# Performance work log

Hardware: AMD Instinct MI355X
Metric: run time of the kernel (lower is better)

Reference implementation:

```python
"""Hybrid autoregressive decoder trunk: 4 post-norm (DeepNorm) layers.

Each layer: macaron half-step SwiGLU FFN -> token mixing -> macaron half-step SwiGLU FFN,
with x <- LayerNorm(alpha * x + sublayer(x)) around every sub-layer.
Even layers: one combined input projection feeding two parallel head groups,
  (A) DSA-style sparse attention (lightweight indexer, top-k key selection, gathered keys) and
  (B) differential attention (two softmax maps per head, learned lambda);
  head outputs are concatenated into one output projection.
Odd layers: Conformer convolution module (pointwise+GLU, causal depthwise conv width 31,
  LayerNorm over channels, swish, pointwise).
A T5-style learned relative-position bias (32 log-spaced buckets per head, one table shared
by all layers) is added to the softmax logits of mixers A and B.

Input  x: (BATCH, SEQ, D_MODEL) float32
Output  : (BATCH, SEQ, D_MODEL)
"""
import math
import jax, jax.numpy as jnp
from jax import lax
import numpy as np

D_MODEL = 1024
BATCH = 2
SEQ = 8192
DEPTH = 4

HA = 8
DA = 64
HI = 8
DI = 64
TOPK_MAX = 256
HB = 4
DB = 64
CONV_W = 31
D_FF = 2816
NUM_BUCKETS = 32
MAX_DISTANCE = 128
QBLK = 128
ALPHA = (2 * DEPTH) ** 0.25
BETA = (8 * DEPTH) ** -0.25
LN_EPS = 1e-5
SPLITS = (HA * DA, HA * DA, HA * DA, HI * DI, DI, HI, HB * 2 * DB, HB * 2 * DB, HB * 2 * DB)
P_MIX = sum(SPLITS)


def layer_norm(x, g, b):
    xf = x.astype(jnp.float32)
    mu = jnp.mean(xf, axis=-1, keepdims=True)
    var = jnp.mean(jnp.square(xf - mu), axis=-1, keepdims=True)
    y = (xf - mu) * lax.rsqrt(var + LN_EPS)
    return (y * g.astype(jnp.float32) + b.astype(jnp.float32)).astype(x.dtype)


def rms_norm(x, g):
    xf = x.astype(jnp.float32)
    y = xf * lax.rsqrt(jnp.mean(jnp.square(xf), axis=-1, keepdims=True) + LN_EPS)
    return (y * g.astype(jnp.float32)).astype(x.dtype)


def swiglu_ffn(x, w_in, w_out):
    a, u = jnp.split(x @ w_in, 2, axis=-1)
    return (jax.nn.silu(a) * u) @ w_out


def t5_bucket(n):
    n = jnp.maximum(n, 0)
    max_exact = NUM_BUCKETS // 2
    nf = jnp.maximum(n, 1).astype(jnp.float32)
    large = max_exact + (jnp.log(nf / max_exact) / math.log(MAX_DISTANCE / max_exact)
                         * (NUM_BUCKETS - max_exact)).astype(jnp.int32)
    large = jnp.minimum(large, NUM_BUCKETS - 1)
    return jnp.where(n < max_exact, n, large)


def dsa_attention(q, k, v, iq, ik, iw, rel_bias):
    B, S = q.shape[0], q.shape[1]
    top_k = min(TOPK_MAX, S // 4)
    n_blocks = S // QBLK
    key_pos = jnp.arange(S)

    def block(i):
        t0 = i * QBLK
        qb = lax.dynamic_slice_in_dim(q, t0, QBLK, axis=1)
        iqb = lax.dynamic_slice_in_dim(iq, t0, QBLK, axis=1)
        iwb = lax.dynamic_slice_in_dim(iw, t0, QBLK, axis=1)
        qpos = t0 + jnp.arange(QBLK)
        causal = key_pos[None, :] <= qpos[:, None]
        idx_logits = jnp.einsum('bqhd,bsd->bqhs', iqb, ik) * (DI ** -0.5)
        score = jnp.einsum('bqh,bqhs->bqs', iwb, jax.nn.relu(idx_logits))
        score = jnp.where(causal[None], score.astype(jnp.float32), -jnp.inf)
        _, sel = lax.top_k(score, top_k)
        valid = sel <= qpos[None, :, None]
        k_sel = jax.vmap(lambda kk, ss: kk[ss])(k, sel)
        v_sel = jax.vmap(lambda vv, ss: vv[ss])(v, sel)
        logits = jnp.einsum('bqhd,bqkhd->bhqk', qb, k_sel).astype(jnp.float32) * (DA ** -0.5)
        bias = rel_bias[t5_bucket(qpos[None, :, None] - sel)]
        logits = logits + jnp.transpose(bias, (0, 3, 1, 2)).astype(jnp.float32)
        logits = jnp.where(valid[:, None], logits, -jnp.inf)
        p = jax.nn.softmax(logits, axis=-1).astype(v.dtype)
        return jnp.einsum('bhqk,bqkhd->bqhd', p, v_sel)

    out = lax.map(block, jnp.arange(n_blocks))
    return jnp.transpose(out, (1, 0, 2, 3, 4)).reshape(B, S, HA, DA)


def diff_attention(q, k, v, lam_full, rel_bias):
    B, S = q.shape[0], q.shape[1]
    n_blocks = S // QBLK
    key_pos = jnp.arange(S)

    def block(i):
        t0 = i * QBLK
        qb = lax.dynamic_slice_in_dim(q, t0, QBLK, axis=1)
        qpos = t0 + jnp.arange(QBLK)
        causal = key_pos[None, :] <= qpos[:, None]
        logits = jnp.einsum('bqhmd,bshmd->bhmqs', qb, k).astype(jnp.float32) * (DB ** -0.5)
        bias = rel_bias[t5_bucket(qpos[:, None] - key_pos[None, :])]
        logits = logits + jnp.transpose(bias, (2, 0, 1))[None, :, None].astype(jnp.float32)
        logits = jnp.where(causal[None, None, None], logits, -jnp.inf)
        p = jax.nn.softmax(logits, axis=-1)
        attn = (p[:, :, 0] - lam_full * p[:, :, 1]).astype(v.dtype)
        return jnp.einsum('bhqs,bshe->bqhe', attn, v)

    out = lax.map(block, jnp.arange(n_blocks))
    return jnp.transpose(out, (1, 0, 2, 3, 4)).reshape(B, S, HB, 2 * DB)


def attention_mixer(x, w_in, ik_g, ik_b, lam, subln_g, w_out, rel_bias, layer_idx):
    B, S, _ = x.shape
    h = x @ w_in
    qa, ka, va, iq, ik, iw, qb, kb, vb = jnp.split(h, np.cumsum(SPLITS)[:-1].tolist(), axis=-1)
    ik = layer_norm(ik, ik_g, ik_b)
    iw = iw * (HI ** -0.5)
    o_a = dsa_attention(qa.reshape(B, S, HA, DA), ka.reshape(B, S, HA, DA), va.reshape(B, S, HA, DA),
                        iq.reshape(B, S, HI, DI), ik, iw, rel_bias[:, :HA])
    lam_init = 0.8 - 0.6 * math.exp(-0.3 * layer_idx)
    lamf = lam.astype(jnp.float32)
    lam_full = jnp.exp(jnp.sum(lamf[0] * lamf[1])) - jnp.exp(jnp.sum(lamf[2] * lamf[3])) + lam_init
    o_b = diff_attention(qb.reshape(B, S, HB, 2, DB), kb.reshape(B, S, HB, 2, DB),
                         vb.reshape(B, S, HB, 2 * DB), lam_full, rel_bias[:, HA:])
    o_b = rms_norm(o_b, subln_g) * (1.0 - lam_init)
    o = jnp.concatenate([o_a.reshape(B, S, HA * DA), o_b.reshape(B, S, HB * 2 * DB)], axis=-1)
    return o @ w_out


def conv_module(x, w_in, dw, dw_b, g, b, w_out):
    h = x @ w_in
    a, gate = jnp.split(h, 2, axis=-1)
    h = a * jax.nn.sigmoid(gate)
    h = lax.conv_general_dilated(h, dw[:, None, :].astype(h.dtype), window_strides=(1,),
                                 padding=[(CONV_W - 1, 0)],
                                 dimension_numbers=('NWC', 'WIO', 'NWC'),
                                 feature_group_count=D_MODEL) + dw_b
    h = jax.nn.silu(layer_norm(h, g, b))
    return h @ w_out


def setup_inputs(seed: int = 0) -> dict:
    key = jax.random.key(seed)
    ks = jax.random.split(key, 24)
    n_even = (DEPTH + 1) // 2
    n_odd = DEPTH // 2
    D = D_MODEL
    f32 = jnp.float32
    nrm = lambda k, shape, s: (jax.random.normal(k, shape, f32) * s)
    return {
        "x": nrm(ks[0], (BATCH, SEQ, D), 1.0),
        "ffn_in": nrm(ks[1], (DEPTH, 2, D, 2 * D_FF), D ** -0.5),
        "ffn_out": nrm(ks[2], (DEPTH, 2, D_FF, D), BETA * D_FF ** -0.5),
        "ln_g": 1.0 + nrm(ks[3], (DEPTH, 3, D), 0.02),
        "ln_b": nrm(ks[4], (DEPTH, 3, D), 0.02),
        "rel_bias": nrm(ks[5], (NUM_BUCKETS, HA + HB), 0.5),
        "mix_w_in": nrm(ks[6], (n_even, D, P_MIX), D ** -0.5),
        "idx_k_g": 1.0 + nrm(ks[7], (n_even, DI), 0.02),
        "idx_k_b": nrm(ks[8], (n_even, DI), 0.02),
        "diff_lambda": nrm(ks[9], (n_even, 4, DB), 0.1),
        "diff_subln_g": 1.0 + nrm(ks[10], (n_even, 2 * DB), 0.02),
        "mix_w_out": nrm(ks[11], (n_even, D, D), BETA * D ** -0.5),
        "conv_w_in": nrm(ks[12], (n_odd, D, 2 * D), D ** -0.5),
        "conv_dw": nrm(ks[13], (n_odd, CONV_W, D), CONV_W ** -0.5),
        "conv_dw_b": nrm(ks[14], (n_odd, D), 0.02),
        "conv_ln_g": 1.0 + nrm(ks[15], (n_odd, D), 0.02),
        "conv_ln_b": nrm(ks[16], (n_odd, D), 0.02),
        "conv_w_out": nrm(ks[17], (n_odd, D, D), BETA * D ** -0.5),
    }


def reference(x, ffn_in, ffn_out, ln_g, ln_b, rel_bias, mix_w_in, idx_k_g, idx_k_b,
              diff_lambda, diff_subln_g, mix_w_out, conv_w_in, conv_dw, conv_dw_b,
              conv_ln_g, conv_ln_b, conv_w_out):
    for l in range(DEPTH):
        j = l // 2
        x = layer_norm(ALPHA * x + 0.5 * swiglu_ffn(x, ffn_in[l, 0], ffn_out[l, 0]), ln_g[l, 0], ln_b[l, 0])
        if l % 2 == 0:
            m = attention_mixer(x, mix_w_in[j], idx_k_g[j], idx_k_b[j], diff_lambda[j],
                                diff_subln_g[j], mix_w_out[j], rel_bias, l)
        else:
            m = conv_module(x, conv_w_in[j], conv_dw[j], conv_dw_b[j], conv_ln_g[j],
                            conv_ln_b[j], conv_w_out[j])
        x = layer_norm(ALPHA * x + m, ln_g[l, 1], ln_b[l, 1])
        x = layer_norm(ALPHA * x + 0.5 * swiglu_ffn(x, ffn_in[l, 1], ffn_out[l, 1]), ln_g[l, 2], ln_b[l, 2])
    return x
```

## Files before the change

kernel.hip:

```cpp
#include <hip/hip_runtime.h>
#include <hip/hip_cooperative_groups.h>
#include <cstdio>
#include <cstdint>
#include <cmath>
namespace cg = cooperative_groups;
namespace pg8 {
#define PG8_LAS __attribute__((address_space(3)))
typedef unsigned short bf16_t;
typedef short bf16x8 __attribute__((ext_vector_type(8)));
typedef float f32x4 __attribute__((ext_vector_type(4)));
typedef unsigned u32x4 __attribute__((ext_vector_type(4)));
constexpr int BM = 256, BK = 64, HALF = 128, HTB = HALF * BK * 2  , STAGE_BYTES = 8 * HTB, NXCD = 8, WGM = 8;

__host__ __device__ __forceinline__ int lds_byte(int r, int c) { const int st = (r >> 4) * 2 + (c >> 5), rr = r & 15, cc = c & 31, ob = rr * 64 + cc * 2; return st * 1024 + (ob ^ (((ob >> 9) & 1) << 5)); }
__host__ __device__ __forceinline__ void stage_rc(int b, int& R, int& C) { const int st = b / 1024, sb = b % 1024, swz = sb ^ (((sb >> 9) & 1) << 5); R = (st >> 1) * 16 + swz / 64; C = (st & 1) * 32 + (swz % 64) / 2; }
__host__ __device__ __forceinline__ int perm32(int rho) { const int n = rho >> 4, i = rho & 15; return 8 * (i >> 2) + 4 * n + (i & 3); }

struct Unit { int pm, pn; };
struct Gemm { const bf16_t* A; const bf16_t* Bt; int M, N, K; };

struct StaticOrder {
    int nM, nN, nwg, G, c;
    __host__ __device__ void init(int M, int N, int G_, int c_) { nM = M / BM; nN = N / BM; nwg = nM * nN; G = G_; c = c_; }
    __host__ __device__ bool next(int i, Unit& u) const {
// ... 121 lines not shown
            const char* a1 = cA + (size_t)(t + 1) * kstep;
            const char* a2 = last ? nA : cA + (size_t)(t + 2) * kstep; const char* b2 = last ? nB : cB + (size_t)(t + 2) * kstep;
            const char* a3 = a2 + kstep; const char* b3 = b2 + kstep;
            if (last && has_next) S.a_ready(nxt);
            if constexpr (SP2) {
            PG8_LDB(B0, 0, 0); PG8_LDB(B1, 0, 1); PG8_SCHED; PG8_LDA(At, 0, 0); PG8_STAGE(PG8_SA(1, 1), a1 + hstep, voffA);
            PG8_WAIT_V(8); PG8_WAIT_L(0); PG8_BAR; PG8_MMA(0, 0, At, B0); PG8_MMA(0, 1, At, B1); PG8_BAR; PG8_SCHED;
            PG8_LDA(At, 0, 1); PG8_STAGE(PG8_SB(0, 0), b2, voffB); PG8_STAGE(PG8_SB(0, 1), b2 + hstep, voffB); PG8_STAGE(PG8_SA(0, 0), a2, voffA);
            PG8_WAIT_V(8); PG8_WAIT_L(0); PG8_BAR; PG8_MMA(1, 0, At, B0); PG8_MMA(1, 1, At, B1); PG8_BAR; PG8_SCHED;
            PG8_LDB(B0, 1, 0); PG8_LDB(B1, 1, 1); PG8_SCHED; PG8_LDA(At, 1, 0); PG8_STAGE(PG8_SA(0, 1), a2 + hstep, voffA);
            PG8_WAIT_V(8); PG8_WAIT_L(0); PG8_BAR; PG8_MMA(0, 0, At, B0); PG8_MMA(0, 1, At, B1); PG8_BAR; PG8_SCHED;
            PG8_LDA(At, 1, 1); PG8_STAGE(PG8_SB(1, 0), b3, voffB); PG8_STAGE(PG8_SB(1, 1), b3 + hstep, voffB); PG8_STAGE(PG8_SA(1, 0), a3, voffA);
            PG8_WAIT_V(8); PG8_WAIT_L(0); PG8_BAR; PG8_MMA(1, 0, At, B0); PG8_MMA(1, 1, At, B1); PG8_BAR; PG8_SCHED;
            } else {
            PG8_LDB(B0, 0, 0); PG8_SCHED; PG8_LDA(At, 0, 0); PG8_STAGE(PG8_SA(1, 1), a1 + hstep, voffA);
            PG8_WAIT_L(8); PG8_BAR; PG8_WAIT_L(0); PG8_MMA(0, 0, At, B0); PG8_BAR; PG8_SCHED;
            PG8_LDB(B1, 0, 1); PG8_STAGE(PG8_SB(0, 0), b2, voffB);
            PG8_BAR; PG8_WAIT_L(0); PG8_MMA(0, 1, At, B1); PG8_BAR;
            PG8_LDA(At, 0, 1); PG8_STAGE(PG8_SA(0, 0), a2, voffA);
            PG8_BAR; PG8_WAIT_L(0); PG8_MMA(1, 0, At, B0); PG8_BAR; PG8_SCHED;
            PG8_STAGE(PG8_SB(0, 1), b2 + hstep, voffB);
            PG8_WAIT_V(6); PG8_BAR; PG8_MMA(1, 1, At, B1); PG8_BAR;
            PG8_LDB(B0, 1, 0); PG8_SCHED; PG8_LDA(At, 1, 0); PG8_STAGE(PG8_SA(0, 1), a2 + hstep, voffA);
            PG8_WAIT_L(8); PG8_BAR; PG8_WAIT_L(0); PG8_MMA(0, 0, At, B0); PG8_BAR; PG8_SCHED;
            PG8_LDB(B1, 1, 1); PG8_STAGE(PG8_SB(1, 0), b3, voffB);
            PG8_BAR; PG8_WAIT_L(0); PG8_MMA(0, 1, At, B1); PG8_BAR;
            PG8_LDA(At, 1, 1); PG8_STAGE(PG8_SA(1, 0), a3, voffA);
            PG8_BAR; PG8_WAIT_L(0); PG8_MMA(1, 0, At, B0); PG8_BAR; PG8_SCHED;
            PG8_STAGE(PG8_SB(1, 1), b3 + hstep, voffB);
            PG8_WAIT_V(6); PG8_BAR; PG8_MMA(1, 1, At, B1); PG8_BAR;
            }
        }
        if constexpr (ALIGN_EPI) { if (wr == 0) PG8_BAR; }
        if constexpr (!Epi::AFTER_DRAIN) { E(acc, cur, wr, wc, fr, fq); S.done(cur); }
        if (!has_next) break;
#pragma unroll
        for (int a = 0; a < 2; ++a)
#pragma unroll
            for (int b = 0; b < 2; ++b)
#pragma unroll
                for (int m = 0; m < 4; ++m)
#pragma unroll
                    for (int n = 0; n < 2; ++n) acc[a][b][m][n] = (f32x4){0.f, 0.f, 0.f, 0.f};
        cur = nxt; cA = nA; cB = nB; ++ui;
        if constexpr (ALIGN_EPI) { if (wr == 1) PG8_BAR; }
    }
    PG8_WAIT_V(0);
    if constexpr (!ALIGN_EPI) { if (wr == 0) PG8_BAR; }
    PG8_BAR;
    if constexpr (Epi::AFTER_DRAIN) { E.fused(acc, cur, wr, wc, fr, fq, lds, wid, lane); S.done(cur); }
#undef PG8_SA
#undef PG8_SB
#undef PG8_STAGE
#undef PG8_LDA
#undef PG8_LDB
#undef PG8_MMA
#undef PG8_WAIT_V
#undef PG8_WAIT_L
#undef PG8_BAR
#undef PG8_SCHED
}
}
#ifndef DUP_DIFF
#define DUP_DIFF 1
#endif
#ifndef DUP_DSA
#define DUP_DSA 1
#endif
#ifndef DUP_ATTB
#define DUP_ATTB 1
#endif
#ifndef DUP_PH
#define DUP_PH 0
#endif
#ifndef DUP_SYNC
#define DUP_SYNC 0
#endif
#ifndef DUP_PRO
#define DUP_PRO 1
#endif
#ifndef DUP_CONV
#define DUP_CONV 1
#endif
#ifndef EN_MASK
#define EN_MASK 0xffff
#endif
#define EN_PRO ((EN_MASK) & 1)
#define EN_GEMM1 ((EN_MASK) & 2)
#define EN_GEMM2 ((EN_MASK) & 4)
#define EN_GEMM3 ((EN_MASK) & 8)
#define EN_LN ((EN_MASK) & 16)
#define EN_IKLN ((EN_MASK) & 32)
#define EN_CONV ((EN_MASK) & 64)
#define EN_DIFF ((EN_MASK) & 128)
#define EN_DSA ((EN_MASK) & 256)
constexpr int SEQ = 8192, NB = 2, MTOK = NB * SEQ, DM = 1024, DFF = 2816, DEPTH = 4;
constexpr int PW = 3840;
constexpr int COL_QA = 0, COL_KA = 512, COL_VA = 1024, COL_IQ = 1536, COL_QB = 2048, COL_KB = 2560, COL_VB = 3072, COL_IK = 3584, COL_IW = 3648;
constexpr int PMIX = 3656;
constexpr float LN_EPS = 1e-5f;
constexpr float ALPHA = 1.6817928305074290f;
constexpr float LOG2E = 1.4426950408889634f;
constexpr int NTHREADS = 512, NWAVES = 8;
constexpr size_t MiB = 1u << 20;
constexpr size_t WS_WFI = 0, SZ_WFI = 11 * MiB;
constexpr size_t WS_WFO = 88 * MiB, SZ_WFO = 5632 * 1024;
constexpr size_t WS_WMI = 132 * MiB, SZ_WMI = (size_t)PW * 1024 * 2;
constexpr size_t WS_WMO = 147 * MiB, SZ_WMO = 2 * MiB;
constexpr size_t WS_WCI = 151 * MiB, SZ_WCI = 4 * MiB;
constexpr size_t WS_WCO = 159 * MiB, SZ_WCO = 2 * MiB;
constexpr size_t WS_XB = 164 * MiB;
constexpr size_t WS_PB = 196 * MiB;
constexpr size_t WS_Y = 316 * MiB;
constexpr size_t WS_SCR = 380 * MiB;
constexpr size_t WS_IK = 508 * MiB;
constexpr size_t WS_BITS = 510 * MiB;
constexpr size_t WS_CTL = 526 * MiB, CTL_BYTES = 65536;
constexpr size_t WS_END = 527 * MiB;
constexpr int LDS_BYTES = 131072 + 8192;
constexpr int LDS_LUT = 131072;

typedef unsigned short bf16;
typedef short bf16x8 __attribute__((ext_vector_type(8)));
typedef short s16x4 __attribute__((ext_vector_type(4)));
typedef float f32x4 __attribute__((ext_vector_type(4)));
typedef float f32x16 __attribute__((ext_vector_type(16)));
typedef unsigned u32x4 __attribute__((ext_vector_type(4)));
typedef unsigned u32x2 __attribute__((ext_vector_type(2)));
#define LAS __attribute__((address_space(3)))

__device__ __forceinline__ unsigned f2bf(float f) { unsigned u = __builtin_bit_cast(unsigned, f); return (u + 0x7fffu + ((u >> 16) & 1u)) >> 16; }
__device__ __forceinline__ unsigned pk2(float lo, float hi) { return f2bf(lo) | (f2bf(hi) << 16); }
__device__ __forceinline__ float bflo(unsigned w) { return __builtin_bit_cast(float, w << 16); }
__device__ __forceinline__ float bfhi(unsigned w) { return __builtin_bit_cast(float, w & 0xffff0000u); }
__device__ __forceinline__ float wave_sum(float v) {
#pragma unroll
    for (int o = 1; o < 64; o <<= 1) v += __shfl_xor(v, o);
    return v;
}
__device__ __forceinline__ int launder_tid() { int t = threadIdx.x; asm volatile("" : "+v"(t)); return t; }
__device__ __forceinline__ int wave_sum_i(int v) {
#pragma unroll
    for (int o = 1; o < 64; o <<= 1) v += __shfl_xor(v, o);
    return v;
}
__device__ __forceinline__ int crow(int r, int hi) { return (r & 3) + 8 * (r >> 2) + 4 * hi; }

struct Params { const float* in[18]; float* out; unsigned char* ws; int ph_lo, ph_hi; };

__device__ __forceinline__ int dest_row(int n, int mode, int NH) {
    if (mode == 0) return n;
    if (mode == 1) { const int hf = n >= NH ? 1 : 0, nn = n - hf * NH; return (nn >> 7) * 256 + hf * 128 + (nn & 127); }
    if (n < 2048) return n;
    if (n < 2112) return COL_IK + (n - 2048);
    if (n < 2120) return COL_IW + (n - 2112);
    return COL_QB + (n - 2120);
}
__device__ __forceinline__ void transpose_item(const float* W, int K, int N, bf16* WT, int mode, LAS float* scr, int item, int lane) {
    const int nblk = (N + 31) / 32, kb = item / nblk, nb = item % nblk, k0 = 64 * kb, n0 = 32 * nb;
    const int nr = n0 + (lane & 31);
#pragma unroll 8
    for (int i = 0; i < 32; ++i) { const int kk = 2 * i + (lane >> 5); scr[kk * 33 + (lane & 31)] = nr < N ? W[(size_t)(k0 + kk) * N + nr] : 0.f; }
    asm volatile("s_waitcnt lgkmcnt(0)" ::: "memory");
    const int c = lane & 7;
#pragma unroll
    for (int j = 0; j < 4; ++j) { const int n = (lane >> 3) + 8 * j; const LAS float* s = scr + (8 * c) * 33 + n;
        u32x4 o; o.x = pk2(s[0 * 33], s[1 * 33]); o.y = pk2(s[2 * 33], s[3 * 33]); o.z = pk2(s[4 * 33], s[5 * 33]); o.w = pk2(s[6 * 33], s[7 * 33]);
        if (n0 + n < N) *(u32x4*)(WT + (size_t)dest_row(n0 + n, mode, N / 2) * K + k0 + 8 * c) = o; }
    asm volatile("s_waitcnt lgkmcnt(0)" ::: "memory");
}
__device__ __forceinline__ void prologue_phase(const Params& p, unsigned char* lds) {
    const int tid = launder_tid(), lane = tid & 63, wave = __builtin_amdgcn_readfirstlane(tid >> 6);
    LAS float* scr = (LAS float*)((LAS unsigned char*)lds + wave * 16384);
    const int gw = blockIdx.x * NWAVES + wave, NGW = gridDim.x * NWAVES;
    unsigned char* ws = p.ws;
    constexpr int I_FI = (1024 / 64) * (5632 / 32), I_FO = (2816 / 64) * (1024 / 32), I_MI = (1024 / 64) * ((PMIX + 31) / 32), I_SQ = (1024 / 64) * (1024 / 32), I_CI = (1024 / 64) * (2048 / 32);
    constexpr int T_FI = 8 * I_FI, T_FO = 8 * I_FO, T_MI = 2 * I_MI, T_MO = 2 * I_SQ, T_CI = 2 * I_CI, T_CO = 2 * I_SQ;
    constexpr int NITEMS = T_FI + T_FO + T_MI + T_MO + T_CI + T_CO;
    for (int it = gw; it < NITEMS; it += NGW) {
        int r = it;
        if (r < T_FI) { const int w = r / I_FI; transpose_item(p.in[1] + (size_t)w * 1024 * 5632, 1024, 5632, (bf16*)(ws + WS_WFI + w * SZ_WFI), 1, scr, r % I_FI, lane); continue; } r -= T_FI;
        if (r < T_FO) { const int w = r / I_FO; transpose_item(p.in[2] + (size_t)w * 2816 * 1024, 2816, 1024, (bf16*)(ws + WS_WFO + w * SZ_WFO), 0, scr, r % I_FO, lane); continue; } r -= T_FO;
        if (r < T_MI) { const int w = r / I_MI; transpose_item(p.in[6] + (size_t)w * 1024 * PMIX, 1024, PMIX, (bf16*)(ws + WS_WMI + w * SZ_WMI), 2, scr, r % I_MI, lane); continue; } r -= T_MI;
        if (r < T_MO) { const int w = r / I_SQ; transpose_item(p.in[11] + (size_t)w * 1024 * 1024, 1024, 1024, (bf16*)(ws + WS_WMO + w * SZ_WMO), 0, scr, r % I_SQ, lane); continue; } r -= T_MO;
        if (r < T_CI) { const int w = r / I_CI; transpose_item(p.in[12] + (size_t)w * 1024 * 2048, 1024, 2048, (bf16*)(ws + WS_WCI + w * SZ_WCI), 1, scr, r % I_CI, lane); continue; } r -= T_CI;
        { const int w = r / I_SQ; transpose_item(p.in[17] + (size_t)w * 1024 * 1024, 1024, 1024, (bf16*)(ws + WS_WCO + w * SZ_WCO), 0, scr, r % I_SQ, lane); }
    }
    const float* x = p.in[0]; bf16* xb = (bf16*)(ws + WS_XB);
    for (int m = gw; m < MTOK; m += NGW) {
        const f32x4* xr = (const f32x4*)(x + (size_t)m * DM) + lane; u32x2* o = (u32x2*)(xb + (size_t)m * DM) + lane;
#pragma unroll
        for (int j = 0; j < 4; ++j) { const f32x4 v = xr[64 * j]; u32x2 w; w.x = pk2(v.x, v.y); w.y = pk2(v.z, v.w); o[64 * j] = w; }
    }
}
__device__ __forceinline__ void ln_phase(const float* Y, const float* g, const float* bta, float* X, bf16* XB) {
    const int tid = launder_tid(), lane = tid & 63, wave = __builtin_amdgcn_readfirstlane(tid >> 6);
    const int gw = blockIdx.x * NWAVES + wave, NGW = gridDim.x * NWAVES;
    f32x4 gv[4], bv[4];
#pragma unroll
    for (int j = 0; j < 4; ++j) { gv[j] = ((const f32x4*)g)[lane + 64 * j]; bv[j] = ((const f32x4*)bta)[lane + 64 * j]; }
    for (int m = gw; m < MTOK; m += NGW) {
        const f32x4* yr = (const f32x4*)(Y + (size_t)m * DM) + lane;
        f32x4 v[4]; float s = 0.f;
#pragma unroll
        for (int j = 0; j < 4; ++j) { v[j] = yr[64 * j]; s += (v[j].x + v[j].y) + (v[j].z + v[j].w); }
        const float mean = wave_sum(s) * (1.f / DM); float s2 = 0.f;
#pragma unroll
        for (int j = 0; j < 4; ++j) { v[j] = v[j] - mean; s2 += (v[j].x * v[j].x + v[j].y * v[j].y) + (v[j].z * v[j].z + v[j].w * v[j].w); }
        const float rstd = 1.0f / sqrtf(wave_sum(s2) * (1.f / DM) + LN_EPS);
        f32x4* xo = (f32x4*)(X + (size_t)m * DM) + lane; u32x2* bo = (u32x2*)(XB + (size_t)m * DM) + lane;
#pragma unroll
        for (int j = 0; j < 4; ++j) { const f32x4 o = v[j] * rstd * gv[j] + bv[j]; xo[64 * j] = o; u32x2 w; w.x = pk2(o.x, o.y); w.y = pk2(o.z, o.w); bo[64 * j] = w; }
    }
}
__device__ __forceinline__ void ikln_phase(const bf16* P, const float* g, const float* bta, bf16* IK) {
    const int gt = blockIdx.x * NTHREADS + launder_tid(), NT = gridDim.x * NTHREADS;
    for (int m = gt; m < MTOK; m += NT) {
        const u32x4* src = (const u32x4*)(P + (size_t)m * PW + COL_IK);
        float v[64]; float s = 0.f;
#pragma unroll
        for (int c = 0; c < 8; ++c) { const u32x4 w = src[c];
            v[8 * c + 0] = bflo(w.x); v[8 * c + 1] = bfhi(w.x); v[8 * c + 2] = bflo(w.y); v[8 * c + 3] = bfhi(w.y);
            v[8 * c + 4] = bflo(w.z); v[8 * c + 5] = bfhi(w.z); v[8 * c + 6] = bflo(w.w); v[8 * c + 7] = bfhi(w.w); }
#pragma unroll
        for (int i = 0; i < 64; ++i) s += v[i];
        const float mean = s * (1.f / 64.f); float s2 = 0.f;
#pragma unroll
// ... 104 lines not shown
            const bf16x8 a1 = *(const LAS bf16x8*)(Kb + (32 + r32) * RS + (map * 64 + d0 * 16 + hi * 8) * 2);
            p0 = __builtin_amdgcn_mfma_f32_32x32x16_bf16(a0, qr[d0], p0, 0, 0, 0);
            p1 = __builtin_amdgcn_mfma_f32_32x32x16_bf16(a1, qr[d0], p1, 0, 0, 0);
        }
        if (qmin - (kb0 + 63) >= 128) {
            const float c = lut[128];
#pragma unroll
            for (int i = 0; i < 16; ++i) { p0[i] = p0[i] * SC + c; p1[i] = p1[i] * SC + c; }
        } else {
#pragma unroll
            for (int i = 0; i < 16; ++i) {
                const int n0 = myq - (kb0 + crow(i, hi)), n1 = n0 - 32;
                const float b0 = lut[n0 < 0 ? 0 : (n0 > 128 ? 128 : n0)], b1 = lut[n1 < 0 ? 0 : (n1 > 128 ? 128 : n1)];
                p0[i] = n0 < 0 ? -INFINITY : p0[i] * SC + b0; p1[i] = n1 < 0 ? -INFINITY : p1[i] * SC + b1;
            }
        }
        float rm = fmaxf(p0[0], p1[0]);
#pragma unroll
        for (int i = 1; i < 16; ++i) rm = fmaxf(rm, fmaxf(p0[i], p1[i]));
        rm = fmaxf(rm, __shfl_xor(rm, 32));
        const float mnew = fmaxf(mrun, rm);
        const float f = __builtin_amdgcn_exp2f(mrun - mnew);
        mrun = mnew;
        float ls = 0.f;
#pragma unroll
        for (int i = 0; i < 16; ++i) { p0[i] = __builtin_amdgcn_exp2f(p0[i] - mnew); p1[i] = __builtin_amdgcn_exp2f(p1[i] - mnew); ls += p0[i] + p1[i]; }
        lrun = lrun * f + ls;
        if (__any(f != 1.0f)) {
            if (hi == 0) wsf[r32] = f;
            __builtin_amdgcn_wave_barrier();
#pragma unroll
            for (int i = 0; i < 16; ++i) { const float fi = wsf[crow(i, hi)];
#pragma unroll
                for (int d = 0; d < 4; ++d) o[d][i] *= fi; }
            __builtin_amdgcn_wave_barrier();
        }
        bf16x8 pa[4]; pa[0] = pack8(p0, 0); pa[1] = pack8(p0, 1); pa[2] = pack8(p1, 0); pa[3] = pack8(p1, 1);
#pragma unroll
        for (int d0 = 0; d0 < 4; ++d0)
#pragma unroll
            for (int ks = 0; ks < 4; ++ks) {
                const LAS unsigned char* vp = Vb + (16 * ks + 4 * hi + q4) * RS + d0 * 64 + vcol;
                const s16x4 lo = vtr(vp), hh = vtr(vp + 8 * RS);
                const bf16x8 vf = __builtin_shufflevector(lo, hh, 0, 1, 2, 3, 4, 5, 6, 7);
                o[d0] = __builtin_amdgcn_mfma_f32_32x32x16_bf16(pa[ks], vf, o[d0], 0, 0, 0);
            }
    }
    lrun += __shfl_xor(lrun, 32);
    if (hi == 0) wsf[r32] = 1.0f / lrun;
    __builtin_amdgcn_wave_barrier();
#pragma unroll
    for (int i = 0; i < 16; ++i) { const float fi = wsf[crow(i, hi)];
#pragma unroll
        for (int d = 0; d < 4; ++d) o[d][i] *= fi; }
    __syncthreads();
    LAS float* X = (LAS float*)lds;
    if (map == 1) {
#pragma unroll
        for (int d = 0; d < 4; ++d)
#pragma unroll
            for (int i = 0; i < 16; ++i) X[(qs * 32 + crow(i, hi)) * 128 + 32 * d + r32] = o[d][i];
    }
    __syncthreads();
    if (map == 0) {
        float gsub[4];
#pragma unroll
        for (int d = 0; d < 4; ++d) gsub[d] = subg[32 * d + r32];
#pragma unroll
        for (int i = 0; i < 16; ++i) {
            float ss = 0.f;
#pragma unroll
            for (int d = 0; d < 4; ++d) { const float v = o[d][i] - lam_full * X[(qs * 32 + crow(i, hi)) * 128 + 32 * d + r32]; o[d][i] = v; ss += v * v; }
#pragma unroll
            for (int sft = 1; sft < 32; sft <<= 1) ss += __shfl_xor(ss, sft);
            const float rs = (1.0f / sqrtf(ss * (1.f / 128.f) + LN_EPS)) * oscale;
            bf16* orow = O + (rowbase + qmin + crow(i, hi)) * DM + 512 + h * 128 + r32;
#pragma unroll
            for (int d = 0; d < 4; ++d) orow[32 * d] = (bf16)f2bf(o[d][i] * rs * gsub[d]);
        }
    }
    __syncthreads();
}

__device__ __forceinline__ void cnt_ge(int& cnt, unsigned k, unsigned c) {
    asm volatile("v_cmp_ge_u32_e32 vcc, %1, %2\n\tv_addc_co_u32_e32 %0, vcc, 0, %0, vcc" : "+v"(cnt) : "v"(k), "v"(c) : "vcc");
}
__device__ __forceinline__ unsigned sel_addr(int& pos, unsigned k, unsigned p, unsigned base, unsigned dummy) {
    unsigned a;
    asm volatile("v_cmp_ge_u32_e32 vcc, %2, %3\n\tv_lshl_add_u32 %1, %0, 2, %4\n\tv_cndmask_b32_e32 %1, %5, %1, vcc\n\tv_addc_co_u32_e32 %0, vcc, 0, %0, vcc"
                 : "+v"(pos), "=&v"(a) : "v"(k), "v"(p), "v"(base), "v"(dummy) : "vcc");
    return a;
}
__device__ __forceinline__ void dsa_unit(unsigned char* ldsg, const bf16* P, const bf16* IK, unsigned long long* bits, float* scr, int b, int t0) {
    LAS unsigned char* lds = (LAS unsigned char*)ldsg;
    const int tid = launder_tid(), lane = tid & 63, wid = __builtin_amdgcn_readfirstlane(tid >> 6);
    const size_t rowbase = (size_t)b * SEQ;
    {
        const int c16 = lane & 15, g4 = lane >> 4;
        const bf16* qrow = P + (rowbase + t0 + c16) * PW;
        bf16x8 bq[8][2];
#pragma unroll
        for (int hh = 0; hh < 8; ++hh)
#pragma unroll
            for (int ks = 0; ks < 2; ++ks) bq[hh][ks] = *(const bf16x8*)(qrow + COL_IQ + hh * 64 + ks * 32 + 8 * g4);
        float w[8];
        { const u32x4 wv = *(const u32x4*)(qrow + COL_IW); w[0] = bflo(wv.x); w[1] = bfhi(wv.x); w[2] = bflo(wv.y); w[3] = bfhi(wv.y); w[4] = bflo(wv.z); w[5] = bfhi(wv.z); w[6] = bflo(wv.w); w[7] = bfhi(wv.w); }
        const int nkt = t0 / 16 + 1;
        for (int kt = wid; kt < nkt; kt += NWAVES) {
            const bf16* krow = IK + (rowbase + 16 * kt + c16) * 64 + 8 * g4;
            const bf16x8 a0 = *(const bf16x8*)krow, a1 = *(const bf16x8*)(krow + 32);
            f32x4 sc = {0.f, 0.f, 0.f, 0.f};
#pragma unroll
            for (int hh = 0; hh < 8; ++hh) {
                f32x4 z = {0.f, 0.f, 0.f, 0.f};
                z = __builtin_amdgcn_mfma_f32_16x16x32_bf16(a0, bq[hh][0], z, 0, 0, 0);
                z = __builtin_amdgcn_mfma_f32_16x16x32_bf16(a1, bq[hh][1], z, 0, 0, 0);
#pragma unroll
                for (int e = 0; e < 4; ++e) sc[e] += w[hh] * fmaxf(z[e], 0.f);
            }
            *(f32x4*)(scr + (size_t)c16 * SEQ + 16 * kt + 4 * g4) = sc;
        }
    }
    __syncthreads();
    for (int qq = wid; qq < 16; qq += NWAVES) {
        const int t = t0 + qq;
        const float* row = scr + (size_t)qq * SEQ;
        unsigned k[128];
#pragma unroll
        for (int r = 0; r < 128; ++r) {
            unsigned key = 0u;
            const int tl = t - r * 64;
            if (tl >= 0) {
                const unsigned u = __builtin_bit_cast(unsigned, row[r * 64 + lane]); key = (u & 0x80000000u) ? ~u : (u | 0x80000000u);
                if (lane > tl) key = 0u;
            }
            k[r] = key;
        }
        unsigned pth = 1u, ptie = 0u; int need = 0, cgt = 0;
        if (t >= 256) {
            pth = 0u; int cntge = 0;
            for (int bit = 31; bit >= 0; --bit) {
                const unsigned c = pth | (1u << bit);
                int c0 = 0;
#pragma unroll
                for (int r = 0; r < 128; ++r) cnt_ge(c0, k[r], c);
                const int cnt = wave_sum_i(c0);
                if (cnt >= 256) { pth = c; cntge = cnt; }
                if (cnt == 256) break;
            }
            if (cntge != 256) {
                int c0 = 0;
#pragma unroll
                for (int r = 0; r < 128; ++r) cnt_ge(c0, k[r], pth + 1u);
                cgt = wave_sum_i(c0); need = 256 - cgt; ptie = pth; pth = pth + 1u;
            }
        }
        {
            unsigned w0lo = 0u, w0hi = 0u, w1lo = 0u, w1hi = 0u;
#define WL1(r) { const unsigned long long m0 = __ballot(k[r] >= pth), m1 = __ballot(k[(r) + 64] >= pth); \
                asm volatile("v_writelane_b32 %0, %1, " #r : "+v"(w0lo) : "s"((unsigned)m0)); asm volatile("v_writelane_b32 %0, %1, " #r : "+v"(w0hi) : "s"((unsigned)(m0 >> 32))); \
                asm volatile("v_writelane_b32 %0, %1, " #r : "+v"(w1lo) : "s"((unsigned)m1)); asm volatile("v_writelane_b32 %0, %1, " #r : "+v"(w1hi) : "s"((unsigned)(m1 >> 32))); \
                __builtin_amdgcn_sched_barrier(0); }
#define WL8(a) WL1(a##0) WL1(a##1) WL1(a##2) WL1(a##3) WL1(a##4) WL1(a##5) WL1(a##6) WL1(a##7)
            WL1(0) WL1(1) WL1(2) WL1(3) WL1(4) WL1(5) WL1(6) WL1(7) WL1(8) WL1(9)
            WL1(10) WL1(11) WL1(12) WL1(13) WL1(14) WL1(15) WL1(16) WL1(17) WL1(18) WL1(19)
            WL1(20) WL1(21) WL1(22) WL1(23) WL1(24) WL1(25) WL1(26) WL1(27) WL1(28) WL1(29)
            WL1(30) WL1(31) WL1(32) WL1(33) WL1(34) WL1(35) WL1(36) WL1(37) WL1(38) WL1(39)
            WL1(40) WL1(41) WL1(42) WL1(43) WL1(44) WL1(45) WL1(46) WL1(47) WL1(48) WL1(49)
            WL1(50) WL1(51) WL1(52) WL1(53) WL1(54) WL1(55) WL1(56) WL1(57) WL1(58) WL1(59)
            WL1(60) WL1(61) WL1(62) WL1(63)
#undef WL1
#undef WL8
            u32x2* brow = (u32x2*)(bits + (rowbase + t) * 128);
            u32x2 v0; v0.x = w0lo; v0.y = w0hi; u32x2 v1; v1.x = w1lo; v1.y = w1hi;
            brow[lane] = v0; brow[64 + lane] = v1;
        }
        if (need > 0) {
            asm volatile("s_waitcnt vmcnt(0)" ::: "memory");
            int filled = 0;
#pragma unroll 1
            for (int r = 0; r * 64 <= t && filled < need; ++r) {
                const int s = r * 64 + lane; unsigned key = 0u;
                if (s <= t) { const unsigned u = __builtin_bit_cast(unsigned, row[s]); key = (u & 0x80000000u) ? ~u : (u | 0x80000000u); }
                const bool eq = key == ptie;
                const unsigned long long me = __ballot(eq);
                const int pe = filled + (int)__builtin_amdgcn_mbcnt_hi((unsigned)(me >> 32), __builtin_amdgcn_mbcnt_lo((unsigned)me, 0u));
                const unsigned long long take = __ballot(eq && pe < need);
                if (lane == 0 && take != 0ull) atomicOr(bits + (rowbase + t) * 128 + r, take);
                filled += __popcll(me);
            }
        }
    }
    __syncthreads();
}

__device__ __forceinline__ void dsa_attn_unit(unsigned char* ldsg, const bf16* P, const unsigned long long* bits, bf16* O, int b, int h, int qb) {
    LAS unsigned char* lds = (LAS unsigned char*)ldsg;
    const int tid = launder_tid(), lane = tid & 63, wid = __builtin_amdgcn_readfirstlane(tid >> 6), r32 = lane & 31, hi = lane >> 5;
    const int q0 = qb * 256, qmin = q0 + wid * 32, myq = qmin + r32;
    const size_t rowbase = (size_t)b * SEQ;
    constexpr int RS = 144, TILE = 64 * RS;
    LAS float* wsf = (LAS float*)(lds + 4 * TILE) + wid * 32;
    const LAS float* lut = (const LAS float*)(lds + LDS_LUT) + h * 129;
    bf16x8 qr[4];
    { const bf16* qp = P + (rowbase + myq) * PW + COL_QA + h * 64 + hi * 8;
#pragma unroll
      for (int d0 = 0; d0 < 4; ++d0) qr[d0] = *(const bf16x8*)(qp + d0 * 16); }
    const int NT = 4 * qb + 4;
    f32x16 o[2];
#pragma unroll
    for (int d = 0; d < 2; ++d)
#pragma unroll
        for (int i = 0; i < 16; ++i) o[d][i] = 0.f;
    float mrun = -INFINITY, lrun = 0.f;
    const float SC = 0.125f * LOG2E;
    const int lrow = tid >> 3, lc16 = tid & 7;
    const bf16* kg = P + (rowbase + lrow) * PW + COL_KA + h * 64 + lc16 * 8;
    const bf16* vg = P + (rowbase + lrow) * PW + COL_VA + h * 64 + lc16 * 8;
    u32x4 kr = *(const u32x4*)kg, vr = *(const u32x4*)vg;
    const u32x2* brow = (const u32x2*)(bits + (rowbase + myq) * 128);
    u32x2 wnext = brow[0];
    const int q4 = (lane & 15) >> 2;
    const int vcol = (16 * ((lane >> 4) & 1) + 4 * (lane & 3)) * 2;
    for (int t = 0; t < NT; ++t) {
        const int buf = t & 1;
        LAS unsigned char* Kb = lds + buf * TILE; LAS unsigned char* Vb = lds + (2 + buf) * TILE;
        *(LAS u32x4*)(Kb + lrow * RS + lc16 * 16) = kr; *(LAS u32x4*)(Vb + lrow * RS + lc16 * 16) = vr;
        __syncthreads();
        const u32x2 w = wnext;
        if (t + 1 < NT) { kr = *(const u32x4*)(kg + (size_t)(64 * (t + 1)) * PW); vr = *(const u32x4*)(vg + (size_t)(64 * (t + 1)) * PW); wnext = brow[t + 1]; }
        const int kb0 = 64 * t;
        if (kb0 > qmin + 31) continue;
        if (!__any((w.x | w.y) != 0u)) continue;
        f32x16 p0, p1;
#pragma unroll
        for (int i = 0; i < 16; ++i) { p0[i] = 0.f; p1[i] = 0.f; }
#pragma unroll
        for (int d0 = 0; d0 < 4; ++d0) {
            const bf16x8 a0 = *(const LAS bf16x8*)(Kb + r32 * RS + (d0 * 16 + hi * 8) * 2);
            const bf16x8 a1 = *(const LAS bf16x8*)(Kb + (32 + r32) * RS + (d0 * 16 + hi * 8) * 2);
            p0 = __builtin_amdgcn_mfma_f32_32x32x16_bf16(a0, qr[d0], p0, 0, 0, 0);
            p1 = __builtin_amdgcn_mfma_f32_32x32x16_bf16(a1, qr[d0], p1, 0, 0, 0);
        }
        const unsigned wl = w.x >> (4 * hi), wh = w.y >> (4 * hi);
        if (qmin - (kb0 + 63) >= 128) {
            const float c = lut[128];
#pragma unroll
            for (int i = 0; i < 16; ++i) { const unsigned bm = 1u << ((i & 3) + 8 * (i >> 2));
                p0[i] = (wl & bm) ? p0[i] * SC + c : -INFINITY; p1[i] = (wh & bm) ? p1[i] * SC + c : -INFINITY; }
        } else {
#pragma unroll
            for (int i = 0; i < 16; ++i) { const unsigned bm = 1u << ((i & 3) + 8 * (i >> 2));
                const int n0 = myq - (kb0 + crow(i, hi)), n1 = n0 - 32;
                const float b0 = lut[n0 < 0 ? 0 : (n0 > 128 ? 128 : n0)], b1 = lut[n1 < 0 ? 0 : (n1 > 128 ? 128 : n1)];
                p0[i] = (wl & bm) ? p0[i] * SC + b0 : -INFINITY; p1[i] = (wh & bm) ? p1[i] * SC + b1 : -INFINITY; }
        }
        float rm = fmaxf(p0[0], p1[0]);
#pragma unroll
        for (int i = 1; i < 16; ++i) rm = fmaxf(rm, fmaxf(p0[i], p1[i]));
        rm = fmaxf(rm, __shfl_xor(rm, 32));
        const float mnew = fmaxf(mrun, rm);
        const float msafe = (mnew == -INFINITY) ? 0.f : mnew;
        const float f = (mrun == -INFINITY) ? 1.0f : __builtin_amdgcn_exp2f(mrun - msafe);
        mrun = mnew;
        float ls = 0.f;
#pragma unroll
        for (int i = 0; i < 16; ++i) { p0[i] = __builtin_amdgcn_exp2f(p0[i] - msafe); p1[i] = __builtin_amdgcn_exp2f(p1[i] - msafe); ls += p0[i] + p1[i]; }
        lrun = lrun * f + ls;
        if (__any(f != 1.0f)) {
            if (hi == 0) wsf[r32] = f;
            __builtin_amdgcn_wave_barrier();
#pragma unroll
            for (int i = 0; i < 16; ++i) { const float fi = wsf[crow(i, hi)]; o[0][i] *= fi; o[1][i] *= fi; }
            __builtin_amdgcn_wave_barrier();
// ... 228 lines not shown
```

Measured before the change: 6.193 ms.

## Specialize DSA top-k select by causal length and speed up wave reductions

The per-query top-k radix select now runs in a templated routine instantiated for 32/64/96/128 register chunks and dispatched on the query position. Early queries no longer load and count all 128 chunks of scores. Counting handles two chunks per asm step using separate carry masks. The wave integer sum switches from shuffles to DPP row ops plus readlanes. An agent-scope acquire fence is also added before selection. The cost is four code instantiations, which may raise register pressure and instruction-cache footprint.

```diff
diff --git a/kernel.hip b/kernel.hip
--- a/kernel.hip
+++ b/kernel.hip
@@ -227,6 +227,9 @@
 #ifndef DUP_CONV
 #define DUP_CONV 1
 #endif
+#ifndef SEL_A
+#define SEL_A 64
+#endif
 #ifndef EN_MASK
 #define EN_MASK 0xffff
 #endif
@@ -285,9 +288,11 @@
 }
 __device__ __forceinline__ int launder_tid() { int t = threadIdx.x; asm volatile("" : "+v"(t)); return t; }
 __device__ __forceinline__ int wave_sum_i(int v) {
-#pragma unroll
-    for (int o = 1; o < 64; o <<= 1) v += __shfl_xor(v, o);
-    return v;
+    v += __builtin_amdgcn_update_dpp(0, v, 0xB1, 0xf, 0xf, false);
+    v += __builtin_amdgcn_update_dpp(0, v, 0x4E, 0xf, 0xf, false);
+    v += __builtin_amdgcn_update_dpp(0, v, 0x141, 0xf, 0xf, false);
+    v += __builtin_amdgcn_update_dpp(0, v, 0x140, 0xf, 0xf, false);
+    return __builtin_amdgcn_readlane(v, 0) + __builtin_amdgcn_readlane(v, 16) + __builtin_amdgcn_readlane(v, 32) + __builtin_amdgcn_readlane(v, 48);
 }
 __device__ __forceinline__ int crow(int r, int hi) { return (r & 3) + 8 * (r >> 2) + 4 * hi; }
 
@@ -558,14 +563,76 @@
     __syncthreads();
 }
 
-__device__ __forceinline__ void cnt_ge(int& cnt, unsigned k, unsigned c) {
-    asm volatile("v_cmp_ge_u32_e32 vcc, %1, %2\n\tv_addc_co_u32_e32 %0, vcc, 0, %0, vcc" : "+v"(cnt) : "v"(k), "v"(c) : "vcc");
-}
-__device__ __forceinline__ unsigned sel_addr(int& pos, unsigned k, unsigned p, unsigned base, unsigned dummy) {
-    unsigned a;
-    asm volatile("v_cmp_ge_u32_e32 vcc, %2, %3\n\tv_lshl_add_u32 %1, %0, 2, %4\n\tv_cndmask_b32_e32 %1, %5, %1, vcc\n\tv_addc_co_u32_e32 %0, vcc, 0, %0, vcc"
-                 : "+v"(pos), "=&v"(a) : "v"(k), "v"(p), "v"(base), "v"(dummy) : "vcc");
-    return a;
+__device__ __forceinline__ void cnt_ge2(int& a0, int& a1, unsigned k0, unsigned k1, unsigned c) {
+    unsigned long long m;
+    asm volatile("v_cmp_ge_u32_e32 vcc, %3, %5\n\tv_cmp_ge_u32_e64 %2, %4, %5\n\ts_nop 0\n\tv_addc_co_u32_e32 %0, vcc, 0, %0, vcc\n\tv_addc_co_u32_e64 %1, %2, 0, %1, %2"
+                 : "+v"(a0), "+v"(a1), "=&s"(m) : "v"(k0), "v"(k1), "v"(c) : "vcc");
+}
+template <int NREG>
+__device__ __forceinline__ void select_query(const float* row, int t, int lane, unsigned long long* brow64) {
+    unsigned k[NREG];
+#pragma unroll
+    for (int r = 0; r < NREG; ++r) k[r] = __builtin_bit_cast(unsigned, row[r * 64 + lane]);
+#pragma unroll
+    for (int r = 0; r < NREG; ++r) {
+        const unsigned u = k[r]; unsigned key = u ^ ((unsigned)((int)u >> 31) | 0x80000000u);
+        const int tl = t - r * 64;
+        if (tl < 63) asm volatile("v_cmp_lt_i32_e32 vcc, %1, %2\n\ts_nop 1\n\tv_cndmask_b32_e64 %0, %0, 0, vcc" : "+v"(key) : "s"(tl), "v"(lane) : "vcc");
+        k[r] = key;
+    }
+    unsigned pth = 1u, ptie = 0u; int need = 0, cgt = 0;
+    if (t >= 256) {
+        pth = 0u; int cntge = 0;
+        for (int bit = 31; bit >= 0; --bit) {
+            const unsigned c = pth | (1u << bit);
+            int c0 = 0, c1 = 0;
+#pragma unroll
+            for (int r = 0; r < NREG; r += 2) cnt_ge2(c0, c1, k[r], k[r + 1], c);
+            const int cnt = wave_sum_i(c0 + c1);
+            if (cnt >= 256) { pth = c; cntge = cnt; }
+            if (cnt == 256) break;
+        }
+        if (cntge != 256) {
+            int c0 = 0, c1 = 0;
+#pragma unroll
+            for (int r = 0; r < NREG; r += 2) cnt_ge2(c0, c1, k[r], k[r + 1], pth + 1u);
+            cgt = wave_sum_i(c0 + c1); need = 256 - cgt; ptie = pth; pth = pth + 1u;
+        }
+    }
+    {
+        unsigned w0lo = 0u, w0hi = 0u, w1lo = 0u, w1hi = 0u;
+#define WL1(r) { if constexpr ((r) < NREG) { const unsigned long long m0 = __ballot(k[(r) < NREG ? (r) : 0] >= pth); \
+                asm volatile("s_nop 1\n\tv_writelane_b32 %0, %1, " #r : "+v"(w0lo) : "s"((unsigned)m0)); asm volatile("v_writelane_b32 %0, %1, " #r : "+v"(w0hi) : "s"((unsigned)(m0 >> 32))); } \
+            if constexpr ((r) + 64 < NREG) { const unsigned long long m1 = __ballot(k[(r) + 64 < NREG ? (r) + 64 : 0] >= pth); \
+                asm volatile("s_nop 1\n\tv_writelane_b32 %0, %1, " #r : "+v"(w1lo) : "s"((unsigned)m1)); asm volatile("v_writelane_b32 %0, %1, " #r : "+v"(w1hi) : "s"((unsigned)(m1 >> 32))); } \
+            __builtin_amdgcn_sched_barrier(0); }
+        WL1(0) WL1(1) WL1(2) WL1(3) WL1(4) WL1(5) WL1(6) WL1(7) WL1(8) WL1(9)
+        WL1(10) WL1(11) WL1(12) WL1(13) WL1(14) WL1(15) WL1(16) WL1(17) WL1(18) WL1(19)
+        WL1(20) WL1(21) WL1(22) WL1(23) WL1(24) WL1(25) WL1(26) WL1(27) WL1(28) WL1(29)
+        WL1(30) WL1(31) WL1(32) WL1(33) WL1(34) WL1(35) WL1(36) WL1(37) WL1(38) WL1(39)
+        WL1(40) WL1(41) WL1(42) WL1(43) WL1(44) WL1(45) WL1(46) WL1(47) WL1(48) WL1(49)
+        WL1(50) WL1(51) WL1(52) WL1(53) WL1(54) WL1(55) WL1(56) WL1(57) WL1(58) WL1(59)
+        WL1(60) WL1(61) WL1(62) WL1(63)
+#undef WL1
+        u32x2* brow = (u32x2*)brow64;
+        u32x2 v0; v0.x = w0lo; v0.y = w0hi; u32x2 v1; v1.x = w1lo; v1.y = w1hi;
+        brow[lane] = v0; brow[64 + lane] = v1;
+    }
+    if (need > 0) {
+        asm volatile("s_waitcnt vmcnt(0)" ::: "memory");
+        int filled = 0;
+#pragma unroll 1
+        for (int r = 0; r * 64 <= t && filled < need; ++r) {
+            const int s = r * 64 + lane; unsigned key = 0u;
+            if (s <= t) { const unsigned u = __builtin_bit_cast(unsigned, row[s]); key = (u & 0x80000000u) ? ~u : (u | 0x80000000u); }
+            const bool eq = key == ptie;
+            const unsigned long long me = __ballot(eq);
+            const int pe = filled + (int)__builtin_amdgcn_mbcnt_hi((unsigned)(me >> 32), __builtin_amdgcn_mbcnt_lo((unsigned)me, 0u));
+            const unsigned long long take = __ballot(eq && pe < need);
+            if (lane == 0 && take != 0ull) atomicOr(brow64 + r, take);
+            filled += __popcll(me);
+        }
+    }
 }
 __device__ __forceinline__ void dsa_unit(unsigned char* ldsg, const bf16* P, const bf16* IK, unsigned long long* bits, float* scr, int b, int t0) {
     LAS unsigned char* lds = (LAS unsigned char*)ldsg;
@@ -598,74 +665,16 @@
         }
     }
     __syncthreads();
+    __builtin_amdgcn_fence(__ATOMIC_ACQUIRE, "agent");
     for (int qq = wid; qq < 16; qq += NWAVES) {
         const int t = t0 + qq;
         const float* row = scr + (size_t)qq * SEQ;
-        unsigned k[128];
-#pragma unroll
-        for (int r = 0; r < 128; ++r) {
-            unsigned key = 0u;
-            const int tl = t - r * 64;
-            if (tl >= 0) {
-                const unsigned u = __builtin_bit_cast(unsigned, row[r * 64 + lane]); key = (u & 0x80000000u) ? ~u : (u | 0x80000000u);
-                if (lane > tl) key = 0u;
-            }
-            k[r] = key;
-        }
-        unsigned pth = 1u, ptie = 0u; int need = 0, cgt = 0;
-        if (t >= 256) {
-            pth = 0u; int cntge = 0;
-            for (int bit = 31; bit >= 0; --bit) {
-                const unsigned c = pth | (1u << bit);
-                int c0 = 0;
-#pragma unroll
-                for (int r = 0; r < 128; ++r) cnt_ge(c0, k[r], c);
-                const int cnt = wave_sum_i(c0);
-                if (cnt >= 256) { pth = c; cntge = cnt; }
-                if (cnt == 256) break;
-            }
-            if (cntge != 256) {
-                int c0 = 0;
-#pragma unroll
-                for (int r = 0; r < 128; ++r) cnt_ge(c0, k[r], pth + 1u);
-                cgt = wave_sum_i(c0); need = 256 - cgt; ptie = pth; pth = pth + 1u;
-            }
-        }
-        {
-            unsigned w0lo = 0u, w0hi = 0u, w1lo = 0u, w1hi = 0u;
-#define WL1(r) { const unsigned long long m0 = __ballot(k[r] >= pth), m1 = __ballot(k[(r) + 64] >= pth); \
-                asm volatile("v_writelane_b32 %0, %1, " #r : "+v"(w0lo) : "s"((unsigned)m0)); asm volatile("v_writelane_b32 %0, %1, " #r : "+v"(w0hi) : "s"((unsigned)(m0 >> 32))); \
-                asm volatile("v_writelane_b32 %0, %1, " #r : "+v"(w1lo) : "s"((unsigned)m1)); asm volatile("v_writelane_b32 %0, %1, " #r : "+v"(w1hi) : "s"((unsigned)(m1 >> 32))); \
-                __builtin_amdgcn_sched_barrier(0); }
-#define WL8(a) WL1(a##0) WL1(a##1) WL1(a##2) WL1(a##3) WL1(a##4) WL1(a##5) WL1(a##6) WL1(a##7)
-            WL1(0) WL1(1) WL1(2) WL1(3) WL1(4) WL1(5) WL1(6) WL1(7) WL1(8) WL1(9)
-            WL1(10) WL1(11) WL1(12) WL1(13) WL1(14) WL1(15) WL1(16) WL1(17) WL1(18) WL1(19)
-            WL1(20) WL1(21) WL1(22) WL1(23) WL1(24) WL1(25) WL1(26) WL1(27) WL1(28) WL1(29)
-            WL1(30) WL1(31) WL1(32) WL1(33) WL1(34) WL1(35) WL1(36) WL1(37) WL1(38) WL1(39)
-            WL1(40) WL1(41) WL1(42) WL1(43) WL1(44) WL1(45) WL1(46) WL1(47) WL1(48) WL1(49)
-            WL1(50) WL1(51) WL1(52) WL1(53) WL1(54) WL1(55) WL1(56) WL1(57) WL1(58) WL1(59)
-            WL1(60) WL1(61) WL1(62) WL1(63)
-#undef WL1
-#undef WL8
-            u32x2* brow = (u32x2*)(bits + (rowbase + t) * 128);
-            u32x2 v0; v0.x = w0lo; v0.y = w0hi; u32x2 v1; v1.x = w1lo; v1.y = w1hi;
-            brow[lane] = v0; brow[64 + lane] = v1;
-        }
-        if (need > 0) {
-            asm volatile("s_waitcnt vmcnt(0)" ::: "memory");
-            int filled = 0;
-#pragma unroll 1
-            for (int r = 0; r * 64 <= t && filled < need; ++r) {
-                const int s = r * 64 + lane; unsigned key = 0u;
-                if (s <= t) { const unsigned u = __builtin_bit_cast(unsigned, row[s]); key = (u & 0x80000000u) ? ~u : (u | 0x80000000u); }
-                const bool eq = key == ptie;
-                const unsigned long long me = __ballot(eq);
-                const int pe = filled + (int)__builtin_amdgcn_mbcnt_hi((unsigned)(me >> 32), __builtin_amdgcn_mbcnt_lo((unsigned)me, 0u));
-                const unsigned long long take = __ballot(eq && pe < need);
-                if (lane == 0 && take != 0ull) atomicOr(bits + (rowbase + t) * 128 + r, take);
-                filled += __popcll(me);
-            }
-        }
+        unsigned long long* brow64 = bits + (rowbase + t) * 128;
+        const int nch = (t >> 6) + 1;
+        if (nch <= 32) select_query<32>(row, t, lane, brow64);
+        else if (nch <= 64) select_query<64>(row, t, lane, brow64);
+        else if (nch <= 96) select_query<96>(row, t, lane, brow64);
+        else select_query<128>(row, t, lane, brow64);
     }
     __syncthreads();
 }
```

Result: faster. 5.870 ms (-5.2%).
